# Kernel tuning notes

Measured on AMD Instinct MI355X. Metric: run time of the kernel, lower is better.

The kernel has to match this reference:

```python
import math
import jax, jax.numpy as jnp
from jax import lax

D_MODEL = 1024
BATCH = 32
SEQ = 256
DEPTH = 4
DEC_BATCH = 8
DEC_SEQ = 4096
PAST_LEN = 256

GRID_W = 64
N_EVEN = (DEPTH + 1) // 2
N_ODD = DEPTH // 2
A_WIDTH = D_MODEL // 2
A_GROUPS = 4
A_CH = A_WIDTH // A_GROUPS
CHUNK = 128
B_WIDTH = D_MODEL // 2
HYENA_ORDER = 2
FILTER_BANDS = 16
FILTER_EMB = 2 * FILTER_BANDS + 1
FILTER_HIDDEN = 64
IN_EVEN = 2 * A_WIDTH + (HYENA_ORDER + 1) * B_WIDTH
MIX_EVEN = A_WIDTH + B_WIDTH
MLA_HEADS = 8
Q_RANK = D_MODEL // 2
KV_RANK = D_MODEL // 4
NOPE_DIM = 128
ROPE_DIM = 64
V_DIM = 128
QK_DIM = NOPE_DIM + ROPE_DIM
ROPE_BASE = 10000.0
Q_BLOCK = 128
D_FF = ((8 * D_MODEL // 3 + 127) // 128) * 128
EPS = 1e-6


def rmsnorm(x, g):
    xf = x.astype(jnp.float32)
    y = xf * lax.rsqrt(jnp.mean(xf * xf, axis=-1, keepdims=True) + EPS)
    return (y * g.astype(jnp.float32)).astype(x.dtype)


def dwconv3(x, w, b):
    xp = jnp.pad(x, ((0, 0), (1, 1), (0, 0)))
    return xp[:, :-2] * w[0] + xp[:, 1:-1] * w[1] + xp[:, 2:] * w[2] + b


def adaln(cond, w, b):
    m = jax.nn.silu(cond) @ w + b
    return jnp.split(m[:, None, :], 6, axis=-1)


def axial_rope(x, seq_len):
    rows = seq_len // GRID_W
    row = jnp.repeat(jnp.arange(rows), GRID_W)
    col = jnp.tile(jnp.arange(GRID_W), rows)
    half = ROPE_DIM // 2
    inv = 1.0 / (ROPE_BASE ** (jnp.arange(0, half, 2, dtype=jnp.float32) / half))

    def rot(xa, pos):
        ang = pos.astype(jnp.float32)[:, None] * inv[None]
        cos = jnp.cos(ang)[None, :, None, :]
        sin = jnp.sin(ang)[None, :, None, :]
        x1, x2 = jnp.split(xa.astype(jnp.float32), 2, axis=-1)
        return jnp.concatenate([x1 * cos - x2 * sin, x2 * cos + x1 * sin], axis=-1)

    xr, xc = jnp.split(x, 2, axis=-1)
    return jnp.concatenate([rot(xr, row), rot(xc, col)], axis=-1).astype(x.dtype)


def rope_heads(x, seq_len):
    return jnp.concatenate([x[..., :NOPE_DIM], axial_rope(x[..., NOPE_DIM:], seq_len)], axis=-1)


def hyena_filters(L, w1, b1, w2, b2, w3, freq, decay):
    f32 = jnp.float32
    t = jnp.arange(L, dtype=f32)
    tn = t / L
    bands = jnp.arange(1, FILTER_BANDS + 1, dtype=f32)
    ang = (2.0 * math.pi) * tn[:, None] * bands[None]
    z = jnp.concatenate([tn[:, None], jnp.sin(ang), jnp.cos(ang)], axis=-1)
    fr = freq.astype(f32)
    h = jnp.sin(fr * (z @ w1.astype(f32) + b1.astype(f32)))
    h = jnp.sin(fr * (h @ w2.astype(f32) + b2.astype(f32)))
    h = (h @ w3.astype(f32)).reshape(L, HYENA_ORDER, B_WIDTH)
    dist = jnp.abs(t - L // 2) / L
    h = h * jnp.exp(-jnp.abs(decay.astype(f32))[None] * dist[:, None, None])
    return h / (jnp.sum(jnp.abs(h), axis=0, keepdims=True) + EPS)


def long_conv(u, h, d):
    L = u.shape[1]
    n = 2 * L
    y = jnp.fft.irfft(jnp.fft.rfft(u, n=n, axis=1) * jnp.fft.rfft(h, n=n, axis=0)[None], n=n, axis=1)
    return y[:, L // 2: L // 2 + L] + u * d.astype(jnp.float32)


def even_mixer(h, P, i):
    B, L, _ = h.shape
    p = h @ P['mix_w_in'][i]
    u, v = jnp.split(jax.nn.gelu(p[..., :2 * A_WIDTH]), 2, axis=-1)
    v = v.reshape(B, L // CHUNK, CHUNK, A_GROUPS, A_CH)
    s = jnp.einsum('gpq,bnqgc->bnpgc', P['sgu_w'][i], v) + P['sgu_b'][i].T[None, None, :, :, None]
    a_out = u * s.reshape(B, L, A_WIDTH)
    xb = dwconv3(p[..., 2 * A_WIDTH:], P['hy_conv_w'][i], P['hy_conv_b'][i]).astype(jnp.float32)
    vb, x1, x2 = jnp.split(xb, 3, axis=-1)
    filt = hyena_filters(L, P['hy_f_w1'][i], P['hy_f_b1'][i], P['hy_f_w2'][i], P['hy_f_b2'][i],
                         P['hy_f_w3'][i], P['hy_f_freq'][i], P['hy_decay'][i])
    d = P['hy_d'][i]
    z = x1 * long_conv(vb, filt[:, 0], d[0])
    z = x2 * long_conv(z, filt[:, 1], d[1])
    return jnp.concatenate([a_out, z.astype(h.dtype)], axis=-1) @ P['mix_w_out'][i]


def mla_queries(h, P, j):
    B, L, _ = h.shape
    q = (rmsnorm(h @ P['mla_w_dq'][j], P['mla_q_norm'][j]) @ P['mla_w_uq'][j]).reshape(B, L, MLA_HEADS, QK_DIM)
    return rmsnorm(q, P['mla_q_head_norm'][j])


def mla_compress(h, P, j):
    dkv = h @ P['mla_w_dkv'][j]
    return rmsnorm(dkv[..., :KV_RANK], P['mla_kv_norm'][j]), dkv[..., KV_RANK:]


def mla_expand(ckv, krope, P, j):
    B, L, _ = ckv.shape
    kv = (ckv @ P['mla_w_ukv'][j]).reshape(B, L, MLA_HEADS, NOPE_DIM + V_DIM)
    k = jnp.concatenate([kv[..., :NOPE_DIM],
                         jnp.broadcast_to(krope[:, :, None, :], (B, L, MLA_HEADS, ROPE_DIM))], axis=-1)
    return rmsnorm(k, P['mla_k_head_norm'][j]), kv[..., NOPE_DIM:]


def block_attention(q, k, v):
    B, Lq, H, Dk = q.shape
    nb = Lq // Q_BLOCK
    scale = 1.0 / math.sqrt(Dk)
    qb = q.reshape(B, nb, Q_BLOCK, H, Dk).transpose(1, 0, 2, 3, 4)

    def one(qblk):
        s = jnp.einsum('bqhd,bkhd->bhqk', qblk, k).astype(jnp.float32) * scale
        pr = jax.nn.softmax(s, axis=-1)
        return jnp.einsum('bhqk,bkhd->bqhd', pr.astype(v.dtype), v)

    out = lax.map(one, qb)
    return out.transpose(1, 0, 2, 3, 4).reshape(B, Lq, H * v.shape[-1])


def conv_ffn(h, P, l):
    up = dwconv3(h @ P['ffn_w_up'][l], P['ffn_conv_w'][l], P['ffn_conv_b'][l])
    g, u = jnp.split(up, 2, axis=-1)
    return (jax.nn.silu(g) * u) @ P['ffn_w_down'][l]


def trunk(x, cond, P, ctx_cache):
    B, L, _ = x.shape
    latent = ctx_cache is not None
    new_ckv = []
    new_kr = []
    for l in range(DEPTH):
        sh1, sc1, g1, sh2, sc2, g2 = adaln(cond, P['ada_w'][l], P['ada_b'][l])
        h = rmsnorm(x, P['norm_g'][l, 0]) * (1.0 + sc1) + sh1
        if l % 2 == 0:
            out = even_mixer(h, P, l // 2)
        else:
            j = l // 2
            q = mla_queries(h, P, j)
            ckv, kr = mla_compress(h, P, j)
            k, v = mla_expand(ckv, kr, P, j)
            if latent:
                q = rope_heads(q, L)
                k = rope_heads(k, L)
                kc, vc = mla_expand(ctx_cache[0][:, j], ctx_cache[1][:, j], P, j)
                k = jnp.concatenate([k, kc], axis=1)
                v = jnp.concatenate([v, vc], axis=1)
            else:
                new_ckv.append(ckv)
                new_kr.append(kr)
            out = block_attention(q, k, v) @ P['mla_w_o'][j]
        x = x + g1 * out
        h = rmsnorm(x, P['norm_g'][l, 1]) * (1.0 + sc2) + sh2
        x = x + g2 * conv_ffn(h, P, l)
    return x, new_ckv, new_kr


def setup_inputs(seed: int = 0) -> dict:
    key = jax.random.key(seed)
    ks = iter(jax.random.split(key, 64))

    def nrm(shape, scale):
        return jax.random.normal(next(ks), shape, jnp.float32) * scale

    def gain(shape):
        return 1.0 + nrm(shape, 0.05)

    D = D_MODEL
    return {
        'x_prompt': nrm((BATCH, SEQ, D), 1.0),
        'x_sample': nrm((DEC_BATCH, DEC_SEQ, D), 1.0),
        'cache_ckv': nrm((DEC_BATCH, N_ODD, PAST_LEN, KV_RANK), 1.0),
        'cache_krope': nrm((DEC_BATCH, N_ODD, PAST_LEN, ROPE_DIM), 1.0),
        'c': nrm((DEC_BATCH, D), 1.0),
        'c_ctx': nrm((D,), 1.0),
        'ada_w': nrm((DEPTH, D, 6 * D), 0.5 * D ** -0.5),
        'ada_b': nrm((DEPTH, 6 * D), 0.02),
        'norm_g': gain((DEPTH, 2, D)),
        'mix_w_in': nrm((N_EVEN, D, IN_EVEN), D ** -0.5),
        'sgu_w': nrm((N_EVEN, A_GROUPS, CHUNK, CHUNK), CHUNK ** -0.5),
        'sgu_b': nrm((N_EVEN, A_GROUPS, CHUNK), 0.02),
        'hy_conv_w': nrm((N_EVEN, 3, (HYENA_ORDER + 1) * B_WIDTH), 3 ** -0.5),
        'hy_conv_b': nrm((N_EVEN, (HYENA_ORDER + 1) * B_WIDTH), 0.02),
        'hy_f_w1': nrm((N_EVEN, FILTER_EMB, FILTER_HIDDEN), FILTER_EMB ** -0.5),
        'hy_f_b1': nrm((N_EVEN, FILTER_HIDDEN), 0.02),
        'hy_f_w2': nrm((N_EVEN, FILTER_HIDDEN, FILTER_HIDDEN), FILTER_HIDDEN ** -0.5),
        'hy_f_b2': nrm((N_EVEN, FILTER_HIDDEN), 0.02),
        'hy_f_w3': nrm((N_EVEN, FILTER_HIDDEN, HYENA_ORDER * B_WIDTH), FILTER_HIDDEN ** -0.5),
        'hy_f_freq': 1.0 + nrm((N_EVEN, FILTER_HIDDEN), 0.1),
        'hy_decay': jax.random.uniform(next(ks), (N_EVEN, HYENA_ORDER, B_WIDTH), jnp.float32, 3.0, 15.0),
        'hy_d': nrm((N_EVEN, HYENA_ORDER, B_WIDTH), 0.1),
        'mix_w_out': nrm((N_EVEN, MIX_EVEN, D), MIX_EVEN ** -0.5),
        'mla_w_dq': nrm((N_ODD, D, Q_RANK), D ** -0.5),
        'mla_q_norm': gain((N_ODD, Q_RANK)),
        'mla_w_uq': nrm((N_ODD, Q_RANK, MLA_HEADS * QK_DIM), Q_RANK ** -0.5),
        'mla_w_dkv': nrm((N_ODD, D, KV_RANK + ROPE_DIM), D ** -0.5),
        'mla_kv_norm': gain((N_ODD, KV_RANK)),
        'mla_w_ukv': nrm((N_ODD, KV_RANK, MLA_HEADS * (NOPE_DIM + V_DIM)), KV_RANK ** -0.5),
        'mla_q_head_norm': gain((N_ODD, QK_DIM)),
        'mla_k_head_norm': gain((N_ODD, QK_DIM)),
        'mla_w_o': nrm((N_ODD, MLA_HEADS * V_DIM, D), (MLA_HEADS * V_DIM) ** -0.5),
        'ffn_w_up': nrm((DEPTH, D, 2 * D_FF), D ** -0.5),
        'ffn_conv_w': nrm((DEPTH, 3, 2 * D_FF), 3 ** -0.5),
        'ffn_conv_b': nrm((DEPTH, 2 * D_FF), 0.02),
        'ffn_w_down': nrm((DEPTH, D_FF, D), D_FF ** -0.5),
    }


def reference(x_prompt, x_sample, cache_ckv, cache_krope, c, c_ctx,
              ada_w, ada_b, norm_g,
              mix_w_in, sgu_w, sgu_b, hy_conv_w, hy_conv_b,
              hy_f_w1, hy_f_b1, hy_f_w2, hy_f_b2, hy_f_w3, hy_f_freq, hy_decay, hy_d, mix_w_out,
              mla_w_dq, mla_q_norm, mla_w_uq, mla_w_dkv, mla_kv_norm, mla_w_ukv,
              mla_q_head_norm, mla_k_head_norm, mla_w_o,
              ffn_w_up, ffn_conv_w, ffn_conv_b, ffn_w_down):
    P = {
        'ada_w': ada_w, 'ada_b': ada_b, 'norm_g': norm_g,
        'mix_w_in': mix_w_in, 'sgu_w': sgu_w, 'sgu_b': sgu_b,
        'hy_conv_w': hy_conv_w, 'hy_conv_b': hy_conv_b,
        'hy_f_w1': hy_f_w1, 'hy_f_b1': hy_f_b1, 'hy_f_w2': hy_f_w2, 'hy_f_b2': hy_f_b2,
        'hy_f_w3': hy_f_w3, 'hy_f_freq': hy_f_freq, 'hy_decay': hy_decay, 'hy_d': hy_d,
        'mix_w_out': mix_w_out,
        'mla_w_dq': mla_w_dq, 'mla_q_norm': mla_q_norm, 'mla_w_uq': mla_w_uq,
        'mla_w_dkv': mla_w_dkv, 'mla_kv_norm': mla_kv_norm, 'mla_w_ukv': mla_w_ukv,
        'mla_q_head_norm': mla_q_head_norm, 'mla_k_head_norm': mla_k_head_norm, 'mla_w_o': mla_w_o,
        'ffn_w_up': ffn_w_up, 'ffn_conv_w': ffn_conv_w, 'ffn_conv_b': ffn_conv_b, 'ffn_w_down': ffn_w_down,
    }
    y_prompt, ckv_list, kr_list = trunk(x_prompt, c_ctx[None, :], P, None)
    new_cache_ckv = jnp.stack(ckv_list, axis=1)
    new_cache_krope = jnp.stack(kr_list, axis=1)
# ... rest of the reference not shown
```

## Files before the change

### kernel.hip

```cpp
#include <hip/hip_runtime.h>
#include <hip/hip_cooperative_groups.h>
#include <cstdio>
namespace cg = cooperative_groups;

typedef unsigned short u16;
using bf16x8 = __attribute__((ext_vector_type(8))) short;
using f32x4 = __attribute__((ext_vector_type(4))) float;
using f32x16 = __attribute__((ext_vector_type(16))) float;
#define DI __device__ __forceinline__

constexpr int T = 40960;
constexpr int TP = 8192;
constexpr int TK = 43008;
constexpr float EPS = 1e-6f;
constexpr size_t LDS_BYTES = 139264;

constexpr size_t OFF_WMIXIN = 0;
constexpr size_t OFF_WMIXOUT = OFF_WMIXIN + (size_t)2 * 2560 * 1024 * 2;
constexpr size_t OFF_WDQKV = OFF_WMIXOUT + (size_t)2 * 1024 * 1024 * 2;
constexpr size_t OFF_WUQ = OFF_WDQKV + (size_t)2 * 1024 * 1024 * 2;
constexpr size_t OFF_WUKV = OFF_WUQ + (size_t)2 * 1536 * 512 * 2;
constexpr size_t OFF_WO = OFF_WUKV + (size_t)2 * 2048 * 256 * 2;
constexpr size_t OFF_WSGU = OFF_WO + (size_t)2 * 1024 * 1024 * 2;
constexpr size_t OFF_WUP = OFF_WSGU + (size_t)2 * 4 * 128 * 128 * 2;
// ... 48 lines not shown
DI int condrow(int m) { return m < TP ? 0 : 1 + ((m - TP) >> 12); }
template <int MASK> DI float shx(float v, int lane) {
  if (MASK == 32) return __int_as_float(__builtin_amdgcn_ds_bpermute((lane ^ 32) << 2, __float_as_int(v)));
  return __int_as_float(__builtin_amdgcn_ds_swizzle(__float_as_int(v), (MASK << 10) | 0x1f));
}
DI float wave_sum(float v, int lane) {
  v += shx<32>(v, lane); v += shx<16>(v, lane); v += shx<8>(v, lane);
  v += shx<4>(v, lane); v += shx<2>(v, lane); v += shx<1>(v, lane); return v;
}
DI int opaque_i(int x) { asm volatile("" : "+s"(x)); return x; }
DI int first_unit(int base) { const int G = opaque_i((int)gridDim.x); int r = (int)blockIdx.x - (base % G); if (r < 0) r += G; return r; }
DI const float* xin_row(const PV& p, int l, int m) {
  if (l == 0) return m < TP ? p.in(0) + (size_t)m * 1024 : p.in(1) + (size_t)(m - TP) * 1024;
  return p.out() + (size_t)m * 1024;
}


#define XB_TMO      128
#define XB_XCNT(j)  (256  + 64 * (j))
#define XB_XSUB(j)  (1280 + 64 * (j))
#define XB_XGEN(j)  (2304 + 64 * (j))
#define XB_TOP      3328
#define XB_TOPGEN   3392
#define XB_SPIN_CAP (1u << 22)
#define LASB __attribute__((address_space(3)))
DI unsigned xb_ld(unsigned* p) { return __hip_atomic_load(p, __ATOMIC_RELAXED, __HIP_MEMORY_SCOPE_AGENT); }
DI unsigned xb_add(unsigned* p, unsigned v) { return __hip_atomic_fetch_add(p, v, __ATOMIC_RELAXED, __HIP_MEMORY_SCOPE_AGENT); }
DI unsigned xb_xcc_id() { return (unsigned)__builtin_amdgcn_s_getreg((3 << 11) | 20) & 0xFu; }
#define XB_SPIN(cond, bar) do { unsigned _sp = 0; while (cond) { __builtin_amdgcn_s_sleep(1); \
    if ((++_sp & 255u) == 0u) { if (xb_ld(&(bar)[XB_TMO])) break; if (_sp > XB_SPIN_CAP) { atomicAdd(&(bar)[XB_TMO], 1u); break; } } } } while (0)
struct XcdBarrier { unsigned* bar; unsigned x; volatile LASB unsigned* st; };
DI XcdBarrier xcd_barrier_post(unsigned* bar, volatile LASB unsigned* st) {
  XcdBarrier b; b.bar = bar; b.x = xb_xcc_id(); b.st = st;
  if (TIDX() == 0) (void)xb_add(&bar[XB_XCNT(b.x)], 1u);
  return b;
}
DI void xcd_barrier_complete(unsigned* bar, unsigned x, unsigned& nloc, unsigned& nx) {
  const unsigned G = gridDim.x;
  unsigned sum, cnt, mine, sp = 0u;
  for (;;) {
    sum = 0u; cnt = 0u; mine = 0u;
#pragma unroll
    for (unsigned j = 0; j < 16; ++j) { const unsigned c = xb_ld(&bar[XB_XCNT(j)]); sum += c; cnt += (c > 0u) ? 1u : 0u; mine = (j == x) ? c : mine; }
    if (sum == G) break;
    __builtin_amdgcn_s_sleep(1);
    if ((++sp & 255u) == 0u) { if (xb_ld(&bar[XB_TMO])) break; if (sp > XB_SPIN_CAP) { atomicAdd(&bar[XB_TMO], 1u); break; } }
  }
  nloc = mine > 0u ? mine : 1u; nx = cnt > 0u ? cnt : 1u;
}
DI void xcd_barrier(const XcdBarrier& b) {
  asm volatile("s_waitcnt vmcnt(0)" ::: "memory");
  __syncthreads();
  if (TIDX() == 0) {
    unsigned* bar = b.bar;
    __builtin_amdgcn_s_waitcnt(0);
    unsigned nloc = b.st[0], nx = b.st[1];
    if (nloc == 0u) { xcd_barrier_complete(bar, b.x, nloc, nx); b.st[0] = nloc; b.st[1] = nx; }
    const unsigned old = xb_add(&bar[XB_XSUB(b.x)], 1u);
    const unsigned gen = old / nloc;
    if (old + 1u == (gen + 1u) * nloc) {
      __builtin_amdgcn_fence(__ATOMIC_RELEASE, "agent");
      asm volatile("s_waitcnt vmcnt(0)" ::: "memory");
      const unsigned og = xb_add(&bar[XB_TOP], 1u);
      const unsigned tg = og / nx;
      if (og + 1u == (tg + 1u) * nx) xb_add(&bar[XB_TOPGEN], 1u);
      else XB_SPIN(xb_ld(&bar[XB_TOPGEN]) == tg, bar);
      __builtin_amdgcn_fence(__ATOMIC_ACQUIRE, "agent");
      xb_add(&bar[XB_XGEN(b.x)], 1u);
      asm volatile("s_waitcnt vmcnt(0)" ::: "memory");
    } else {
      XB_SPIN(xb_ld(&bar[XB_XGEN(b.x)]) == gen, bar);
      __builtin_amdgcn_fence(__ATOMIC_ACQUIRE, "agent");
      asm volatile("s_waitcnt vmcnt(0)" ::: "memory");
    }
  }
  __syncthreads();
}

template <int MODE>
DI int rowmap(int n, int row0) {
  if (MODE == 0) return n + row0;
  return n < 2816 ? (n >> 7) * 256 + (n & 127) : ((n - 2816) >> 7) * 256 + 128 + ((n - 2816) & 127);
}
template <int MODE>
DI void convT(const float* __restrict__ src, u16* __restrict__ dst, int K, int N, int row0, char* smem, int& base) {
  u16* tl = (u16*)smem;
  const int tid = TIDX();
  const int nN = N >> 6, nunits = (K >> 6) * nN;
  for (int u = first_unit(base); u < nunits; u += gridDim.x) {
    const int k0 = (u / nN) << 6, n0 = (u % nN) << 6;
#pragma unroll
    for (int i = 0; i < 2; ++i) {
      const int r = (tid >> 4) + 32 * i, c4 = (tid & 15) * 4;
      const float4 v = *(const float4*)(src + (size_t)(k0 + r) * N + n0 + c4);
      tl[(c4 + 0) * 72 + r] = f2bf(v.x); tl[(c4 + 1) * 72 + r] = f2bf(v.y);
      tl[(c4 + 2) * 72 + r] = f2bf(v.z); tl[(c4 + 3) * 72 + r] = f2bf(v.w);
    }
    __syncthreads();
    {
      const int n = tid >> 3, kc = (tid & 7) * 8;
      const uint4 v = *(const uint4*)(tl + n * 72 + kc);
      *(uint4*)(dst + (size_t)rowmap<MODE>(n0 + n, row0) * K + k0 + kc) = v;
    }
    __syncthreads();
  }
  base += nunits;
}

DI void convert_ffn_weights(const PV& p, int l, char* smem, int& base) {
  convT<1>(p.in(32) + (size_t)l * 1024 * 5632, (u16*)(p.ws() + OFF_WUP), 1024, 5632, 0, smem, base);
  convT<0>(p.in(35) + (size_t)l * 2816 * 1024, (u16*)(p.ws() + OFF_WDOWN), 2816, 1024, 0, smem, base);
}

DI void phase_prep(const PV& p, char* smem) {
  const int tid = TIDX();
  int base = 0;
  char* ws = p.ws();
  for (int i = 0; i < 2; ++i) {
    convT<0>(p.in(9) + (size_t)i * 1024 * 2560, (u16*)(ws + OFF_WMIXIN) + (size_t)i * 2560 * 1024, 1024, 2560, 0, smem, base);
    convT<0>(p.in(22) + (size_t)i * 1024 * 1024, (u16*)(ws + OFF_WMIXOUT) + (size_t)i * 1024 * 1024, 1024, 1024, 0, smem, base);
    convT<0>(p.in(23) + (size_t)i * 1024 * 512, (u16*)(ws + OFF_WDQKV) + (size_t)i * 1024 * 1024, 1024, 512, 0, smem, base);
    convT<0>(p.in(26) + (size_t)i * 1024 * 320, (u16*)(ws + OFF_WDQKV) + (size_t)i * 1024 * 1024, 1024, 320, 512, smem, base);
    convT<0>(p.in(25) + (size_t)i * 512 * 1536, (u16*)(ws + OFF_WUQ) + (size_t)i * 1536 * 512, 512, 1536, 0, smem, base);
    convT<0>(p.in(28) + (size_t)i * 256 * 2048, (u16*)(ws + OFF_WUKV) + (size_t)i * 2048 * 256, 256, 2048, 0, smem, base);
    convT<0>(p.in(31) + (size_t)i * 1024 * 1024, (u16*)(ws + OFF_WO) + (size_t)i * 1024 * 1024, 1024, 1024, 0, smem, base);
  }
  convert_ffn_weights(p, 0, smem, base);
  {
    const long gtid = (long)blockIdx.x * blockDim.x + tid, gsz = (long)gridDim.x * blockDim.x;
    for (long i = gtid; i < 2 * 192 * 1024; i += gsz) {
      const int j = (int)(i / (192 * 1024)), r = (int)(i % (192 * 1024));
      ((u16*)(ws + OFF_WDQKV))[(size_t)j * 1024 * 1024 + (size_t)832 * 1024 + r] = 0;
    }
    for (long i = gtid; i < 2 * 4 * 128 * 128; i += gsz) ((u16*)(ws + OFF_WSGU))[i] = f2bf(p.in(10)[i]);
    for (long i = gtid; i < 64 * 16; i += gsz) {
      const int pos = (int)(i >> 4), f = (int)(i & 15);
      const float inv = exp2f(-(float)f * (13.287712379549449f / 16.f));
      float sn, cs;
      sincosf((float)pos * inv, &sn, &cs);
      ((float2*)(ws + OFF_ROPE))[i] = make_float2(cs, sn);
    }
  }
  {
    float* sc = (float*)smem;
    float* part = sc + 9 * 1024;
    __syncthreads();
    for (int i = tid; i < 9 * 1024; i += 512) {
      const int r = i >> 10, k = i & 1023;
      const float c = r == 0 ? p.in(5)[k] : p.in(4)[(r - 1) * 1024 + k];
      sc[i] = silu(c);
    }
    __syncthreads();
    float* MOD = (float*)(ws + OFF_MOD);
    const int nunits = 4 * 96;
    for (int u = first_unit(base); u < nunits; u += gridDim.x) {
      const int l = u / 96, n0 = (u % 96) * 64;
      const int col = n0 + (tid & 63), kg = tid >> 6;
      float acc[9];
#pragma unroll
      for (int r = 0; r < 9; ++r) acc[r] = 0.f;
      const float* w = p.in(6) + (size_t)l * 1024 * 6144 + col;
#pragma unroll 4
      for (int k = kg * 128; k < kg * 128 + 128; ++k) {
        const float wv = w[(size_t)k * 6144];
#pragma unroll
        for (int r = 0; r < 9; ++r) acc[r] += sc[r * 1024 + k] * wv;
      }
#pragma unroll
      for (int r = 0; r < 9; ++r) part[(kg * 9 + r) * 64 + (tid & 63)] = acc[r];
      __syncthreads();
      for (int i = tid; i < 576; i += 512) {
        const int r = i >> 6, cc = i & 63;
        float s = p.in(7)[l * 6144 + n0 + cc];
#pragma unroll
        for (int g = 0; g < 8; ++g) s += part[(g * 9 + r) * 64 + cc];
        MOD[(size_t)(l * 9 + r) * 6144 + n0 + cc] = s;
      }
      __syncthreads();
    }
    base += nunits;
  }
  {
    float* zf = (float*)smem;
    float* h1 = zf + 8 * 36;
    float* H2 = (float*)(ws + OFF_H2);
    const int nunits = 2 * 544;
    for (int u = first_unit(base); u < nunits; u += gridDim.x) {
      const int i = u / 544, tg0 = (u % 544) * 8;
      __syncthreads();
      if (tid < 8 * 33) {
        const int tt = tid / 33, e = tid % 33;
        const int tg = tg0 + tt;
        const float L = tg < 256 ? 256.f : 4096.f;
        const float t = tg < 256 ? (float)tg : (float)(tg - 256);
        const float tn = t / L;
        float v;
        if (e == 0) v = tn;
        else if (e <= 16) v = sinf((6.283185307179586f * tn) * (float)e);
        else v = cosf((6.283185307179586f * tn) * (float)(e - 16));
        zf[tt * 36 + e] = v;
      }
      __syncthreads();
      const int tt = tid >> 6, jj = tid & 63;
      const float fr = p.in(19)[i * 64 + jj];
      {
        float a = p.in(15)[i * 64 + jj];
        const float* w1 = p.in(14) + (size_t)i * 33 * 64 + jj;
        for (int e = 0; e < 33; ++e) a += zf[tt * 36 + e] * w1[e * 64];
        h1[tt * 64 + jj] = sinf(fr * a);
      }
      __syncthreads();
      {
        float a = p.in(17)[i * 64 + jj];
        const float* w2 = p.in(16) + (size_t)i * 64 * 64 + jj;
        for (int e = 0; e < 64; ++e) a += h1[tt * 64 + e] * w2[e * 64];
        H2[((size_t)i * 4352 + tg0 + tt) * 64 + jj] = sinf(fr * a);
      }
    }
    base += nunits;
    __syncthreads();
  }
}

DI void phase_filters(const PV& p, char* smem) {
  const int tid = TIDX();
  float* w3s = (float*)smem;
  float* red = w3s + 512;
  float* nrm = red + 512;
  float* hbuf = nrm + 8;
  const float* H2 = (const float*)(p.ws() + OFF_H2);
  u16* FILT = (u16*)(p.ws() + OFF_FILT);
  for (int u = blockIdx.x; u < 512; u += gridDim.x) {
    const int kind = (u >> 7) & 1, i = u >> 8, cg8 = (u & 127) * 8;
    const int L = kind ? 4096 : 256, tbase = kind ? 256 : 0;
    __syncthreads();
    { const int j = tid >> 3, cc = tid & 7; w3s[j * 8 + cc] = p.in(18)[((size_t)i * 64 + j) * 1024 + cg8 + cc]; }
    __syncthreads();
    const int cc = tid & 7, tq = tid >> 3;
    const int col = cg8 + cc, o = col >> 9, c = col & 511;
    const float dec = fabsf(p.in(20)[(i * 2 + o) * 512 + c]);
    float asum = 0.f;
    for (int t = tq; t < L; t += 64) {
      const float4* hr = (const float4*)(H2 + ((size_t)i * 4352 + tbase + t) * 64);
      float a = 0.f;
#pragma unroll
// ... 192 lines not shown
#define G8_STAGE(bufoff, gbase) do { _Pragma("unroll") for (int _i = 0; _i < 2; ++_i) \
    __builtin_amdgcn_global_load_lds((const unsigned*)((const char*)(gbase) + voff[_i]), (LAS unsigned*)(lds + (bufoff) + ldsw + _i * 8192), 16, 0, 0); } while (0)
#define G8_STAGEA(bufoff, gbase) do { _Pragma("unroll") for (int _i = 0; _i < 2; ++_i) \
    __builtin_amdgcn_global_load_lds((const unsigned*)((const char*)(gbase) + voffA[_i]), (LAS unsigned*)(lds + (bufoff) + ldsw + _i * 8192), 16, 0, 0); } while (0)
#define G8_LDA(dst, b, h) do { _Pragma("unroll") for (int m = 0; m < 4; ++m) _Pragma("unroll") for (int k = 0; k < 2; ++k) dst[m][k] = *(const LAS bf16x8*)(lds + G8_SA(b, h) + aoff + m * 2048 + k * 1024); } while (0)
#define G8_LDB(dst, b, h) do { _Pragma("unroll") for (int n = 0; n < 2; ++n) _Pragma("unroll") for (int k = 0; k < 2; ++k) dst[n][k] = *(const LAS bf16x8*)(lds + G8_SB(b, h) + boff + n * 2048 + k * 1024); } while (0)
#define G8_MMA(ai, bj, At_, Bt_) do { __builtin_amdgcn_s_setprio(1); _Pragma("unroll") for (int m = 0; m < 4; ++m) _Pragma("unroll") for (int n = 0; n < 2; ++n) _Pragma("unroll") for (int k = 0; k < 2; ++k) \
    acc[ai][bj][m][n] = __builtin_amdgcn_mfma_f32_16x16x32_bf16(Bt_[n][k], At_[m][k], acc[ai][bj][m][n], 0, 0, 0); __builtin_amdgcn_s_setprio(0); } while (0)
#define G8_WAIT_V(n) asm volatile("s_waitcnt vmcnt(" #n ")" ::: "memory")
#define G8_WAIT_L(n) asm volatile("s_waitcnt lgkmcnt(" #n ")" ::: "memory")
#define G8_BAR __builtin_amdgcn_s_barrier()
#define G8_SCHED __builtin_amdgcn_sched_barrier(0)
  int cpm, cpn, npm = 0, npn = 0, ui = 0;
  if (!S.next(0, cpm, cpn)) return;
  f32x4 acc[2][2][4][2];
#pragma unroll
  for (int a = 0; a < 2; ++a)
#pragma unroll
    for (int b = 0; b < 2; ++b)
#pragma unroll
      for (int m = 0; m < 4; ++m)
#pragma unroll
        for (int n = 0; n < 2; ++n) acc[a][b][m][n] = f32x4{0.f, 0.f, 0.f, 0.f};
  bf16x8 At[4][2], B0[2][2], B1[2][2];
  const char* cA = (const char*)A + (size_t)cpm * tstep; const char* cB = (const char*)Bt + (size_t)cpn * tstep;
  G8_STAGE(G8_SB(0, 0), cB); G8_STAGEA(G8_SA(0, 0), cA); G8_STAGE(G8_SB(0, 1), cB + hstep); G8_STAGEA(G8_SA(0, 1), cA + hstepA);
  if (wr == 1) G8_BAR;
  G8_WAIT_V(4); G8_BAR;
  G8_STAGE(G8_SB(1, 0), cB + kstep); G8_STAGEA(G8_SA(1, 0), cA + kstepA); G8_STAGE(G8_SB(1, 1), cB + hstep + kstep);
  G8_WAIT_V(6); G8_BAR;
  for (;;) {
    const bool has_next = S.next(ui + 1, npm, npn);
    const char* nA = has_next ? (const char*)A + (size_t)npm * tstep : cA; const char* nB = has_next ? (const char*)Bt + (size_t)npn * tstep : cB;
#pragma unroll 1
    for (int t = 0; t < nt; t += 2) {
      const bool last = (t == nt - 2);
      const char* a1 = cA + (size_t)(t + 1) * kstepA;
      const char* a2 = last ? nA : cA + (size_t)(t + 2) * kstepA; const char* b2 = last ? nB : cB + (size_t)(t + 2) * kstep;
      const char* a3 = a2 + kstepA; const char* b3 = b2 + kstep;
      G8_LDB(B0, 0, 0); G8_SCHED; G8_LDA(At, 0, 0); G8_STAGEA(G8_SA(1, 1), a1 + hstepA);
      G8_WAIT_L(8); G8_BAR; G8_WAIT_L(0); G8_MMA(0, 0, At, B0); G8_BAR; G8_SCHED;
      G8_LDB(B1, 0, 1); G8_STAGE(G8_SB(0, 0), b2);
      G8_BAR; G8_WAIT_L(0); G8_MMA(0, 1, At, B1); G8_BAR;
      G8_LDA(At, 0, 1); G8_STAGEA(G8_SA(0, 0), a2);
      G8_BAR; G8_WAIT_L(0); G8_MMA(1, 0, At, B0); G8_BAR; G8_SCHED;
      G8_STAGE(G8_SB(0, 1), b2 + hstep);
      G8_WAIT_V(6); G8_BAR; G8_MMA(1, 1, At, B1); G8_BAR;
      G8_LDB(B0, 1, 0); G8_SCHED; G8_LDA(At, 1, 0); G8_STAGEA(G8_SA(0, 1), a2 + hstepA);
      G8_WAIT_L(8); G8_BAR; G8_WAIT_L(0); G8_MMA(0, 0, At, B0); G8_BAR; G8_SCHED;
      G8_LDB(B1, 1, 1); G8_STAGE(G8_SB(1, 0), b3);
      G8_BAR; G8_WAIT_L(0); G8_MMA(0, 1, At, B1); G8_BAR;
      G8_LDA(At, 1, 1); G8_STAGEA(G8_SA(1, 0), a3);
      G8_BAR; G8_WAIT_L(0); G8_MMA(1, 0, At, B0); G8_BAR; G8_SCHED;
      G8_STAGE(G8_SB(1, 1), b3 + hstep);
      G8_WAIT_V(6); G8_BAR; G8_MMA(1, 1, At, B1); G8_BAR;
    }
    { const int t2 = TIDX(), w2 = __builtin_amdgcn_readfirstlane(t2 >> 6), l2 = t2 & 63; E(acc, cpm, cpn, w2 >> 2, w2 & 3, l2 & 15, l2 >> 4); }
    if (!has_next) break;
#pragma unroll
    for (int a = 0; a < 2; ++a)
#pragma unroll
      for (int b = 0; b < 2; ++b)
#pragma unroll
        for (int m = 0; m < 4; ++m)
#pragma unroll
          for (int n = 0; n < 2; ++n) acc[a][b][m][n] = f32x4{0.f, 0.f, 0.f, 0.f};
    cpm = npm; cpn = npn; cA = nA; cB = nB; ++ui;
  }
  G8_WAIT_V(0);
  if (wr == 0) G8_BAR;
  G8_BAR;
#undef G8_SA
#undef G8_SB
#undef G8_STAGE
#undef G8_STAGEA
#undef G8_LDA
#undef G8_LDB
#undef G8_MMA
#undef G8_WAIT_V
#undef G8_WAIT_L
#undef G8_BAR
#undef G8_SCHED
}
template <class F> struct ElemEpi {
  F f;
  DI void operator()(const f32x4 (&acc)[2][2][4][2], int pm, int pn, int wr, int wc, int fr, int fq) const {
    const int row0 = pm * 256 + wr * 64 + fr, col0 = pn * 256 + wc * 32 + 4 * fq;
#pragma unroll
    for (int ai = 0; ai < 2; ++ai)
#pragma unroll
      for (int m = 0; m < 4; ++m)
#pragma unroll
        for (int bj = 0; bj < 2; ++bj)
#pragma unroll
          for (int n = 0; n < 2; ++n) f(row0 + ai * 128 + m * 16, col0 + bj * 128 + n * 16, acc[ai][bj][m][n]);
  }
};
template <class F> DI ElemEpi<F> make_epi(F f) { return ElemEpi<F>{f}; }
template <int NM, int NN, int NN1, int SM1, int SN1, int SM2, int SN2, class F>
DI void gemm8_job(char* smem, const u16* A, const u16* Bt, int K, F f) {
  TileSched<NM, NN, NN1, SM1, SN1, SM2, SN2> S; S.init();
  gemm8(smem, A, Bt, K, S, make_epi(f));
}

DI void phase_mix_in(const PV& p, int i, char* smem) {
  const u16* H = (const u16*)(p.ws() + OFF_A + A_H);
  const u16* W = (const u16*)(p.ws() + OFF_WMIXIN) + (size_t)i * 2560 * 1024;
  u16* MIX = (u16*)(p.ws() + OFF_B + B_MIX);
  u16* VT = (u16*)(p.ws() + OFF_B + B_VT);
  u16* PRT = (u16*)(p.ws() + OFF_B + B_PRT);
  auto epi = [=](int m, int n, f32x4 v) {
    if (n < 512) {
      *(uint2*)(MIX + (size_t)m * 1024 + n) = pack4(gelu_tanh(v[0]), gelu_tanh(v[1]), gelu_tanh(v[2]), gelu_tanh(v[3]));
    } else if (n < 1024) {
      const int nn = n - 512, g = nn >> 7, c = nn & 127, chunk = m >> 7, q = m & 127;
      u16* b = VT + ((size_t)(g * 320 + chunk) * 128 + c) * 128 + q;
#pragma unroll
      for (int j = 0; j < 4; ++j) b[j * 128] = f2bf(gelu_tanh(v[j]));
    } else {
      const int cp = n - 1024;
      size_t off; int stride;
      if (m < TP) { off = (size_t)(m & ~255) * 1536 + (size_t)cp * 256 + (m & 255); stride = 256; }
      else { const int mm = m - TP; off = (size_t)(TP + (mm & ~4095)) * 1536 + (size_t)cp * 4096 + (mm & 4095); stride = 4096; }
#pragma unroll
      for (int j = 0; j < 4; ++j) PRT[off + (size_t)j * stride] = f2bf(v[j]);
    }
  };
  gemm8_job<160, 10, 8, 8, 4, 16, 2>(smem, H, W, 1024, epi);
}

DI void phase_sgu(const PV& p, int i, char* smem) {
  const u16* VT = (const u16*)(p.ws() + OFF_B + B_VT);
  const u16* W = (const u16*)(p.ws() + OFF_WSGU) + (size_t)i * 4 * 16384;
  u16* MIX = (u16*)(p.ws() + OFF_B + B_MIX);
  const float* sb = p.in(11) + i * 512;
  for (int u = blockIdx.x; u < 640; u += gridDim.x) {
    const int g = u / 160, tm = u % 160;
    auto epi = [=](int m, int n, f32x4 v, uint2 uu) {
      const int chunk = m >> 7, c = m & 127;
      const int t = chunk * 128 + n;
      const float bias = sb[g * 128 + n];
      u16* dst = MIX + (size_t)t * 1024 + g * 128 + c;
      *(uint2*)dst = pack4(lo16(uu.x) * (v[0] + bias), hi16(uu.x) * (v[1] + bias), lo16(uu.y) * (v[2] + bias), hi16(uu.y) * (v[3] + bias));
    };
    auto pre = [=](int m, int n) { return *(const uint2*)(MIX + (size_t)((m >> 7) * 128 + n) * 1024 + g * 128 + (m & 127)); };
    gemm_tile<false>(VT + (size_t)g * 320 * 128 * 128, 128, W + (size_t)g * 16384, 128, 128, tm * 256, 0, smem, epi, pre);
  }
}

DI size_t prt_off(int kind, int b, int cp) {
  return kind ? (size_t)(TP + b * 4096) * 1536 + (size_t)cp * 4096 : (size_t)(b * 256) * 1536 + (size_t)cp * 256;
}
DI size_t zt_off(int kind, int b, int c) {
  return kind ? (size_t)(TP + b * 4096) * 512 + (size_t)c * 4096 : (size_t)(b * 256) * 512 + (size_t)c * 256;
}
DI void phase_conv(const PV& p, int i, int ord, char* smem) {
  const int tid = TIDX(), lane = tid & 63, wid = tid >> 6;
  const u16* PRT = (const u16*)(p.ws() + OFF_B + B_PRT);
  const u16* FILT = (const u16*)(p.ws() + OFF_FILT);
  const u16* Z1 = (const u16*)(p.ws() + OFF_A + A_Z1);
  u16* ZO = (u16*)(p.ws() + OFF_A + (ord ? A_Z2 : A_Z1));
  const float* cw = p.in(12) + (size_t)i * 3 * 1536;
  const float* cb = p.in(13) + (size_t)i * 1536;
  u16* hc = (u16*)smem;
  char* Ub = smem + 68096;
  for (int u = blockIdx.x; u < 1024; u += gridDim.x) {
// ... 94 lines not shown
            const uint2 uu = *(const uint2*)(Ub + b * US + t * 2);
            const uint2 xx = *(const uint2*)(xrow + t);
            const float em = t > 0 ? bf2f(xrow[t - 1]) : 0.f;
            const float ep = t + 4 < L ? bf2f(xrow[t + 4]) : 0.f;
            const float e0 = lo16(xx.x), e1 = hi16(xx.x), e2 = lo16(xx.y), e3 = hi16(xx.y);
            const float x0 = w0 * em + w1 * e0 + w2 * e1 + bb;
            const float x1 = w0 * e0 + w1 * e1 + w2 * e2 + bb;
            const float x2 = w0 * e1 + w1 * e2 + w2 * e3 + bb;
            const float x3 = w0 * e2 + w1 * e3 + w2 * ep + bb;
            const float y0 = acc[mt][nt][4 * g + 0] + lo16(uu.x) * dsk;
            const float y1 = acc[mt][nt][4 * g + 1] + hi16(uu.x) * dsk;
            const float y2 = acc[mt][nt][4 * g + 2] + lo16(uu.y) * dsk;
            const float y3 = acc[mt][nt][4 * g + 3] + hi16(uu.y) * dsk;
            *(uint2*)(orow + t) = pack4(x0 * y0, x1 * y1, x2 * y2, x3 * y3);
          }
      }
    }
  }
  __syncthreads();
}

DI void phase_ztrans(const PV& p, char* smem) {
  const int tid = TIDX();
  const u16* Z2 = (const u16*)(p.ws() + OFF_A + A_Z2);
  u16* MIX = (u16*)(p.ws() + OFF_B + B_MIX);
  u16* tl = (u16*)smem;
  for (int u = blockIdx.x; u < 640 * 8; u += gridDim.x) {
    const int tt0 = (u >> 3) * 64, c0 = (u & 7) * 64;
    const int kind = tt0 >= TP ? 1 : 0;
    const int b = kind ? (tt0 - TP) >> 12 : tt0 >> 8;
    const int tl0 = kind ? (tt0 - TP) & 4095 : tt0 & 255;
    __syncthreads();
    { const int c = tid >> 3, ch = tid & 7;
      *(uint4*)(tl + c * 72 + ch * 8) = *(const uint4*)(Z2 + zt_off(kind, b, c0 + c) + tl0 + ch * 8); }
    __syncthreads();
    { const int tr = tid >> 3, cc = (tid & 7) * 8;
      uint4 o;
      o.x = (unsigned)tl[(cc + 0) * 72 + tr] | ((unsigned)tl[(cc + 1) * 72 + tr] << 16);
      o.y = (unsigned)tl[(cc + 2) * 72 + tr] | ((unsigned)tl[(cc + 3) * 72 + tr] << 16);
      o.z = (unsigned)tl[(cc + 4) * 72 + tr] | ((unsigned)tl[(cc + 5) * 72 + tr] << 16);
      o.w = (unsigned)tl[(cc + 6) * 72 + tr] | ((unsigned)tl[(cc + 7) * 72 + tr] << 16);
      *(uint4*)(MIX + (size_t)(tt0 + tr) * 1024 + 512 + c0 + cc) = o; }
  }
  __syncthreads();
}

struct EpiResid {
  float* X; const float* x0; const float* x1; const float* gate; int lx;
  DI void operator()(const f32x4 (&acc)[2][2][4][2], int pm, int pn, int wr, int wc, int fr, int fq) const {
    const int rowt = pm * 256, col0 = pn * 256 + wc * 32 + 4 * fq;
    const float* gr = gate + (size_t)condrow(rowt) * 6144 + col0;
    const float* xb = lx == 0 ? (rowt < TP ? x0 + (size_t)rowt * 1024 : x1 + (size_t)(rowt - TP) * 1024) : X + (size_t)rowt * 1024;
    float4 g[2][2];
#pragma unroll
    for (int bj = 0; bj < 2; ++bj)
#pragma unroll
      for (int n = 0; n < 2; ++n) g[bj][n] = *(const float4*)(gr + bj * 128 + n * 16);
#pragma unroll
    for (int ai = 0; ai < 2; ++ai)
#pragma unroll
      for (int mh = 0; mh < 2; ++mh) {
        float4 xo[2][2][2];
#pragma unroll
        for (int mm = 0; mm < 2; ++mm)
#pragma unroll
          for (int bj = 0; bj < 2; ++bj)
#pragma unroll
            for (int n = 0; n < 2; ++n)
              xo[mm][bj][n] = *(const float4*)(xb + (size_t)(wr * 64 + fr + ai * 128 + (2 * mh + mm) * 16) * 1024 + col0 + bj * 128 + n * 16);
#pragma unroll
        for (int mm = 0; mm < 2; ++mm)
#pragma unroll
          for (int bj = 0; bj < 2; ++bj)
#pragma unroll
            for (int n = 0; n < 2; ++n) {
              const f32x4 v = acc[ai][bj][2 * mh + mm][n];
              const float4 x = xo[mm][bj][n], gg = g[bj][n];
              float4 o; o.x = x.x + gg.x * v[0]; o.y = x.y + gg.y * v[1]; o.z = x.z + gg.z * v[2]; o.w = x.w + gg.w * v[3];
              *(float4*)(X + (size_t)(rowt + wr * 64 + fr + ai * 128 + (2 * mh + mm) * 16) * 1024 + col0 + bj * 128 + n * 16) = o;
            }
      }
  }
};
DI void phase_resid_gemm(const PV& p, int l, int lx, const u16* A, int K, const u16* W, int goff, char* smem) {
  EpiResid E;
  E.X = p.out(); E.x0 = p.in(0); E.x1 = p.in(1); E.gate = (const float*)(p.ws() + OFF_MOD) + (size_t)l * 9 * 6144 + goff; E.lx = lx;
  TileSched<160, 4, 4, 8, 4, 32, 1> S; S.init();
  if (K == 2816) gemm8<true>(smem, A, W, K, S, E);
  else gemm8<false>(smem, A, W, K, S, E);
}

DI void phase_dqkv(const PV& p, int j, char* smem) {
  const u16* H = (const u16*)(p.ws() + OFF_A + A_H);
  const u16* W = (const u16*)(p.ws() + OFF_WDQKV) + (size_t)j * 1024 * 1024;
  u16* DQKV = (u16*)(p.ws() + OFF_B + B_DQKV);
  u16* KR = (u16*)(p.ws() + OFF_KR);
  float* okr = p.out() + 46137344;
  auto epi = [=](int m, int n, f32x4 v) {
    if (n < 832) {
      const uint2 pk = pack4(v[0], v[1], v[2], v[3]);
      *(uint2*)(DQKV + (size_t)m * 896 + n) = pk;
      if (n >= 768) {
        const int e = n - 768;
        *(uint2*)(KR + (size_t)m * 64 + e) = pk;
        if (m < TP) {
          float4 o; o.x = v[0]; o.y = v[1]; o.z = v[2]; o.w = v[3];
          *(float4*)(okr + ((size_t)((m >> 8) * 2 + j) * 256 + (m & 255)) * 64 + e) = o;
        }
      }
    }
  };
  gemm8_job<160, 4, 4, 8, 4, 32, 1>(smem, H, W, 1024, epi);
}

DI void phase_mla_norms(const PV& p, int j) {
  const int tid_ = TIDX(); const int lane = tid_ & 63, wid = tid_ >> 6;
  const u16* DQKV = (const u16*)(p.ws() + OFF_B + B_DQKV);
  u16* QN = (u16*)(p.ws() + OFF_A + A_QN);
  u16* CKV = (u16*)(p.ws() + OFF_A + A_CKV);
  u16* KR = (u16*)(p.ws() + OFF_KR);
  float* ockv = p.out() + 41943040;
  const float* qn = p.in(24) + j * 512;
  const float* kvn = p.in(27) + j * 256;
  for (int t = blockIdx.x * 8 + wid; t < TK; t += gridDim.x * 8) {
    if (t < T) {
      const u16* row = DQKV + (size_t)t * 896;
      const uint4 a = *(const uint4*)(row + lane * 8);
      float q[8] = {lo16(a.x), hi16(a.x), lo16(a.y), hi16(a.y), lo16(a.z), hi16(a.z), lo16(a.w), hi16(a.w)};
      float ss = 0.f;
#pragma unroll
      for (int k = 0; k < 8; ++k) ss += q[k] * q[k];
      ss = wave_sum(ss, lane);
      const float r = rsqrtf(ss * (1.f / 512.f) + EPS);
      const float4 g0 = *(const float4*)(qn + lane * 8), g1 = *(const float4*)(qn + lane * 8 + 4);
      uint4 o;
      o.x = pack2(q[0] * r * g0.x, q[1] * r * g0.y); o.y = pack2(q[2] * r * g0.z, q[3] * r * g0.w);
      o.z = pack2(q[4] * r * g1.x, q[5] * r * g1.y); o.w = pack2(q[6] * r * g1.z, q[7] * r * g1.w);
      *(uint4*)(QN + (size_t)t * 512 + lane * 8) = o;
      const uint2 b = *(const uint2*)(row + 512 + lane * 4);
      float kv[4] = {lo16(b.x), hi16(b.x), lo16(b.y), hi16(b.y)};
      float s2 = kv[0] * kv[0] + kv[1] * kv[1] + kv[2] * kv[2] + kv[3] * kv[3];
      s2 = wave_sum(s2, lane);
      const float r2 = rsqrtf(s2 * (1.f / 256.f) + EPS);
      const float4 g2 = *(const float4*)(kvn + lane * 4);
      float4 o2; o2.x = kv[0] * r2 * g2.x; o2.y = kv[1] * r2 * g2.y; o2.z = kv[2] * r2 * g2.z; o2.w = kv[3] * r2 * g2.w;
      *(uint2*)(CKV + (size_t)t * 256 + lane * 4) = pack4(o2.x, o2.y, o2.z, o2.w);
      if (t < TP) *(float4*)(ockv + ((size_t)((t >> 8) * 2 + j) * 256 + (t & 255)) * 256 + lane * 4) = o2;
    } else {
      const int pp = t - T, b = pp >> 8, s = pp & 255;
      const float4 v = *(const float4*)(p.in(2) + ((size_t)(b * 2 + j) * 256 + s) * 256 + lane * 4);
      *(uint2*)(CKV + (size_t)t * 256 + lane * 4) = pack4(v.x, v.y, v.z, v.w);
      if (lane < 16) {
        const float4 w = *(const float4*)(p.in(3) + ((size_t)(b * 2 + j) * 256 + s) * 64 + lane * 4);
        *(uint2*)(KR + (size_t)t * 64 + lane * 4) = pack4(w.x, w.y, w.z, w.w);
      }
    }
  }
}

DI size_t vt_off(int m, int h, int d) {
  if (m < TP) return ((size_t)((m >> 8) * 8 + h) * 128 + d) * 256 + (m & 255);
  if (m < T) { const int mm = m - TP; return VT_SAMPLE_OFF + ((size_t)((mm >> 12) * 8 + h) * 128 + d) * 4352 + (mm & 4095); }
  const int mm = m - T;
  return VT_SAMPLE_OFF + ((size_t)((mm >> 8) * 8 + h) * 128 + d) * 4352 + 4096 + (mm & 255);
}
struct EpiKV {
  u16* Kb; u16* Vt;
  DI void operator()(const f32x4 (&acc)[2][2][4][2], int pm, int pn, int wr, int wc, int fr, int fq) const {
    const int h = pn;
    const int rowt = pm * 256;
    const unsigned ls = rowt < TP ? 256u : 4352u;
    unsigned vbase;
// ... 439 lines not shown
```

Baseline: 8.396 ms.

## Split residual GEMM tail tiles into half-width jobs and widen weight-transpose units

The residual GEMM's 640 tiles on a 256-block grid leave a partial last wave. The new schedule runs two full waves of 256x256 tiles, then splits the remaining 128 tiles into 256x128 halves across all 256 blocks using a new double-buffered half-tile GEMM with its own residual epilogue. Weight-transpose conversion now processes four 64-column slabs per unit, with loads batched before the LDS writes, and the adaLN modulation loop unroll rises to 16. This balances tail load and cuts prep overhead, but adds a separate, less pipelined GEMM path whose speed depends on the grid being exactly 256.

Measured after the change: 8.297 ms. About the same (-1.2%).

```diff
diff --git a/kernel.hip b/kernel.hip
--- a/kernel.hip
+++ b/kernel.hip
@@ -154,25 +154,33 @@
   if (MODE == 0) return n + row0;
   return n < 2816 ? (n >> 7) * 256 + (n & 127) : ((n - 2816) >> 7) * 256 + 128 + ((n - 2816) & 127);
 }
-template <int MODE>
+template <int MODE, int NJ = 4>
 DI void convT(const float* __restrict__ src, u16* __restrict__ dst, int K, int N, int row0, char* smem, int& base) {
   u16* tl = (u16*)smem;
   const int tid = TIDX();
-  const int nN = N >> 6, nunits = (K >> 6) * nN;
+  const int nN = N / (64 * NJ), nunits = (K >> 6) * nN;
   for (int u = first_unit(base); u < nunits; u += gridDim.x) {
-    const int k0 = (u / nN) << 6, n0 = (u % nN) << 6;
-#pragma unroll
-    for (int i = 0; i < 2; ++i) {
-      const int r = (tid >> 4) + 32 * i, c4 = (tid & 15) * 4;
-      const float4 v = *(const float4*)(src + (size_t)(k0 + r) * N + n0 + c4);
-      tl[(c4 + 0) * 72 + r] = f2bf(v.x); tl[(c4 + 1) * 72 + r] = f2bf(v.y);
-      tl[(c4 + 2) * 72 + r] = f2bf(v.z); tl[(c4 + 3) * 72 + r] = f2bf(v.w);
-    }
-    __syncthreads();
-    {
-      const int n = tid >> 3, kc = (tid & 7) * 8;
-      const uint4 v = *(const uint4*)(tl + n * 72 + kc);
-      *(uint4*)(dst + (size_t)rowmap<MODE>(n0 + n, row0) * K + k0 + kc) = v;
+    const int k0 = (u / nN) << 6, n0 = (u % nN) * (64 * NJ);
+    float4 v[2][NJ];
+#pragma unroll
+    for (int i = 0; i < 2; ++i)
+#pragma unroll
+      for (int j = 0; j < NJ; ++j)
+        v[i][j] = *(const float4*)(src + (size_t)(k0 + (tid >> 4) + 32 * i) * N + n0 + (tid & 15) * 4 + 64 * j);
+#pragma unroll
+    for (int i = 0; i < 2; ++i)
+#pragma unroll
+      for (int j = 0; j < NJ; ++j) {
+        const int r = (tid >> 4) + 32 * i, c4 = (tid & 15) * 4 + 64 * j;
+        tl[(c4 + 0) * 72 + r] = f2bf(v[i][j].x); tl[(c4 + 1) * 72 + r] = f2bf(v[i][j].y);
+        tl[(c4 + 2) * 72 + r] = f2bf(v[i][j].z); tl[(c4 + 3) * 72 + r] = f2bf(v[i][j].w);
+      }
+    __syncthreads();
+#pragma unroll
+    for (int j = 0; j < NJ; ++j) {
+      const int n = (tid >> 3) + 64 * j, kc = (tid & 7) * 8;
+      const uint4 o = *(const uint4*)(tl + n * 72 + kc);
+      *(uint4*)(dst + (size_t)rowmap<MODE>(n0 + n, row0) * K + k0 + kc) = o;
     }
     __syncthreads();
   }
@@ -192,7 +200,7 @@
     convT<0>(p.in(9) + (size_t)i * 1024 * 2560, (u16*)(ws + OFF_WMIXIN) + (size_t)i * 2560 * 1024, 1024, 2560, 0, smem, base);
     convT<0>(p.in(22) + (size_t)i * 1024 * 1024, (u16*)(ws + OFF_WMIXOUT) + (size_t)i * 1024 * 1024, 1024, 1024, 0, smem, base);
     convT<0>(p.in(23) + (size_t)i * 1024 * 512, (u16*)(ws + OFF_WDQKV) + (size_t)i * 1024 * 1024, 1024, 512, 0, smem, base);
-    convT<0>(p.in(26) + (size_t)i * 1024 * 320, (u16*)(ws + OFF_WDQKV) + (size_t)i * 1024 * 1024, 1024, 320, 512, smem, base);
+    convT<0, 1>(p.in(26) + (size_t)i * 1024 * 320, (u16*)(ws + OFF_WDQKV) + (size_t)i * 1024 * 1024, 1024, 320, 512, smem, base);
     convT<0>(p.in(25) + (size_t)i * 512 * 1536, (u16*)(ws + OFF_WUQ) + (size_t)i * 1536 * 512, 512, 1536, 0, smem, base);
     convT<0>(p.in(28) + (size_t)i * 256 * 2048, (u16*)(ws + OFF_WUKV) + (size_t)i * 2048 * 256, 256, 2048, 0, smem, base);
     convT<0>(p.in(31) + (size_t)i * 1024 * 1024, (u16*)(ws + OFF_WO) + (size_t)i * 1024 * 1024, 1024, 1024, 0, smem, base);
@@ -232,7 +240,7 @@
 #pragma unroll
       for (int r = 0; r < 9; ++r) acc[r] = 0.f;
       const float* w = p.in(6) + (size_t)l * 1024 * 6144 + col;
-#pragma unroll 4
+#pragma unroll 16
       for (int k = kg * 128; k < kg * 128 + 128; ++k) {
         const float wv = w[(size_t)k * 6144];
 #pragma unroll
@@ -591,6 +599,65 @@
 #undef G8_BAR
 #undef G8_SCHED
 }
+template <bool ABLK, class Epi>
+DI void gemm_half(char* smem, const u16* A, const u16* Bt, int K, int pm, int pn, int nh, const Epi& E) {
+  LAS unsigned char* lds = (LAS unsigned char*)smem;
+  const int tid = TIDX(), wid = __builtin_amdgcn_readfirstlane(tid >> 6), lane = tid & 63, wr = wid >> 2, wc = wid & 3, fr = lane & 15, fq = lane >> 4;
+  const int nt = K / 64;
+  unsigned voff[2], voffA[2];
+#pragma unroll
+  for (int i = 0; i < 2; ++i) { int R, C; g8_stage_rc(tid * 16 + i * 8192, R, C); voff[i] = (unsigned)(R * K + C) * 2u; voffA[i] = ABLK ? (unsigned)(R * 64 + C) * 2u : voff[i]; }
+  const size_t kstep = 128, hstep = (size_t)128 * K * 2, tstep = 2 * hstep;
+  const size_t kstepA = ABLK ? 32768 : kstep, hstepA = ABLK ? 16384 : hstep;
+  const unsigned ldsw = (unsigned)wid * 1024u;
+  const int aoff = g8_lds_byte(wr * 64 + fr, fq * 8), boff = g8_lds_byte(wc * 32 + fr, fq * 8);
+  const char* cA = (const char*)A + (size_t)pm * tstep;
+  const char* cB = (const char*)Bt + (size_t)pn * tstep + (size_t)nh * hstep;
+#define GH_STAGE(s_, kt_) do { _Pragma("unroll") for (int _i = 0; _i < 2; ++_i) { \
+    __builtin_amdgcn_global_load_lds((const unsigned*)(cB + (size_t)(kt_) * kstep + voff[_i]), (LAS unsigned*)(lds + (s_) * 49152 + ldsw + _i * 8192), 16, 0, 0); \
+    __builtin_amdgcn_global_load_lds((const unsigned*)(cA + (size_t)(kt_) * kstepA + voffA[_i]), (LAS unsigned*)(lds + (s_) * 49152 + 16384 + ldsw + _i * 8192), 16, 0, 0); \
+    __builtin_amdgcn_global_load_lds((const unsigned*)(cA + hstepA + (size_t)(kt_) * kstepA + voffA[_i]), (LAS unsigned*)(lds + (s_) * 49152 + 32768 + ldsw + _i * 8192), 16, 0, 0); } } while (0)
+  f32x4 acc[2][4][2];
+#pragma unroll
+  for (int a = 0; a < 2; ++a)
+#pragma unroll
+    for (int m = 0; m < 4; ++m)
+#pragma unroll
+      for (int n = 0; n < 2; ++n) acc[a][m][n] = f32x4{0.f, 0.f, 0.f, 0.f};
+  __syncthreads();
+  GH_STAGE(0, 0);
+  asm volatile("s_waitcnt vmcnt(0)" ::: "memory");
+  __syncthreads();
+#pragma unroll 1
+  for (int kt = 0; kt < nt; ++kt) {
+    if (kt + 1 < nt) GH_STAGE((kt + 1) & 1, kt + 1);
+    const LAS unsigned char* base = lds + (kt & 1) * 49152;
+    bf16x8 B0[2][2];
+#pragma unroll
+    for (int n = 0; n < 2; ++n)
+#pragma unroll
+      for (int k = 0; k < 2; ++k) B0[n][k] = *(const LAS bf16x8*)(base + boff + n * 2048 + k * 1024);
+#pragma unroll
+    for (int ai = 0; ai < 2; ++ai) {
+      bf16x8 At[4][2];
+#pragma unroll
+      for (int m = 0; m < 4; ++m)
+#pragma unroll
+        for (int k = 0; k < 2; ++k) At[m][k] = *(const LAS bf16x8*)(base + 16384 + ai * 16384 + aoff + m * 2048 + k * 1024);
+#pragma unroll
+      for (int m = 0; m < 4; ++m)
+#pragma unroll
+        for (int n = 0; n < 2; ++n)
+#pragma unroll
+          for (int k = 0; k < 2; ++k) acc[ai][m][n] = __builtin_amdgcn_mfma_f32_16x16x32_bf16(B0[n][k], At[m][k], acc[ai][m][n], 0, 0, 0);
+    }
+    asm volatile("s_waitcnt vmcnt(0)" ::: "memory");
+    __syncthreads();
+  }
+#undef GH_STAGE
+  E(acc, pm, pn, nh, wr, wc, fr, fq);
+}
+
 template <class F> struct ElemEpi {
   F f;
   DI void operator()(const f32x4 (&acc)[2][2][4][2], int pm, int pn, int wr, int wc, int fr, int fq) const {
@@ -851,12 +918,60 @@
       }
   }
 };
+struct EpiResidHalf {
+  float* X; const float* x0; const float* x1; const float* gate; int lx;
+  DI void operator()(const f32x4 (&acc)[2][4][2], int pm, int pn, int nh, int wr, int wc, int fr, int fq) const {
+    const int rowt = pm * 256, col0 = pn * 256 + nh * 128 + wc * 32 + 4 * fq;
+    const float* gr = gate + (size_t)condrow(rowt) * 6144 + col0;
+    const float* xb = lx == 0 ? (rowt < TP ? x0 + (size_t)rowt * 1024 : x1 + (size_t)(rowt - TP) * 1024) : X + (size_t)rowt * 1024;
+    float4 g[2];
+#pragma unroll
+    for (int n = 0; n < 2; ++n) g[n] = *(const float4*)(gr + n * 16);
+#pragma unroll
+    for (int ai = 0; ai < 2; ++ai) {
+      float4 xo[4][2];
+#pragma unroll
+      for (int m = 0; m < 4; ++m)
+#pragma unroll
+        for (int n = 0; n < 2; ++n) xo[m][n] = *(const float4*)(xb + (size_t)(wr * 64 + fr + ai * 128 + m * 16) * 1024 + col0 + n * 16);
+#pragma unroll
+      for (int m = 0; m < 4; ++m)
+#pragma unroll
+        for (int n = 0; n < 2; ++n) {
+          const f32x4 v = acc[ai][m][n];
+          const float4 x = xo[m][n], gg = g[n];
+          float4 o; o.x = x.x + gg.x * v[0]; o.y = x.y + gg.y * v[1]; o.z = x.z + gg.z * v[2]; o.w = x.w + gg.w * v[3];
+          *(float4*)(X + (size_t)(rowt + wr * 64 + fr + ai * 128 + m * 16) * 1024 + col0 + n * 16) = o;
+        }
+    }
+  }
+};
+struct ResidSched2 {
+  int c;
+  DI void init() { c = blockIdx.x; }
+  DI bool next(int i, int& pm, int& pn) const {
+    if (gridDim.x == 256) {
+      const int st = (c & 7) + 8 * i;
+      if (st >= 16) return false;
+      pm = st * 8 + ((c >> 3) & 7); pn = c >> 6; return true;
+    }
+    const int L = i * (int)gridDim.x + c; if (L >= 640) return false; pm = L >> 2; pn = L & 3; return true;
+  }
+};
 DI void phase_resid_gemm(const PV& p, int l, int lx, const u16* A, int K, const u16* W, int goff, char* smem) {
   EpiResid E;
   E.X = p.out(); E.x0 = p.in(0); E.x1 = p.in(1); E.gate = (const float*)(p.ws() + OFF_MOD) + (size_t)l * 9 * 6144 + goff; E.lx = lx;
-  TileSched<160, 4, 4, 8, 4, 32, 1> S; S.init();
+  ResidSched2 S; S.init();
   if (K == 2816) gemm8<true>(smem, A, W, K, S, E);
   else gemm8<false>(smem, A, W, K, S, E);
+  if (gridDim.x == 256) {
+    EpiResidHalf EH; EH.X = E.X; EH.x0 = E.x0; EH.x1 = E.x1; EH.gate = E.gate; EH.lx = lx;
+    const int xcd = blockIdx.x & 7, slot = blockIdx.x >> 3;
+    const int st = 16 + (xcd >> 1), ti = (xcd & 1) * 16 + (slot >> 1), nh = slot & 1;
+    const int pm = st * 8 + (ti & 7), pn = ti >> 3;
+    if (K == 2816) gemm_half<true>(smem, A, W, K, pm, pn, nh, EH);
+    else gemm_half<false>(smem, A, W, K, pm, pn, nh, EH);
+  }
 }
 
 DI void phase_dqkv(const PV& p, int j, char* smem) {
```
